# Optimization experiments

Measured on AMD Instinct MI355X. Metric: run time of the kernel, lower is better.

The kernel has to match this reference:

```python
import math
import jax, jax.numpy as jnp
from jax import lax
import numpy as np

D_MODEL = 2048
BATCH = 1
SEQ = 16384
DEPTH = 2

EPS = 1e-6
D_MIX = D_MODEL
GDN_HEADS = 8
GDN_DK = 128
GDN_DV = 128
GDN_CONV = 4
GDN_CHUNK = 64
MLA_HEADS = 4
MLA_Q_RANK = 448
MLA_KV_RANK = 128
MLA_NOPE = 128
MLA_ROPE = 64
MLA_DV = 128
MLA_BLOCK = 128
ROPE_THETA = 10000.0
SWA_HEADS = 8
SWA_KV_HEADS = 2
SWA_DH = 64
SWA_WINDOW = 128
D_FF = 5632
FFN_CONV = 3

GDN_QK = GDN_HEADS * GDN_DK
GDN_V = GDN_HEADS * GDN_DV
MLA_OUT = MLA_HEADS * MLA_DV
SWA_OUT = SWA_HEADS * SWA_DH
SWA_KV = SWA_KV_HEADS * SWA_DH
IN_SIZES = (GDN_QK, GDN_QK, GDN_V, GDN_V, GDN_HEADS, GDN_HEADS,
            MLA_Q_RANK, MLA_KV_RANK, MLA_ROPE,
            SWA_OUT, SWA_KV, SWA_KV)
D_IN = int(sum(IN_SIZES))
IN_SPLITS = tuple(int(s) for s in np.cumsum(IN_SIZES)[:-1])
N_MOD = 6


def rmsnorm(x, w):
    xf = x.astype(jnp.float32)
    y = xf * lax.rsqrt(jnp.mean(xf * xf, axis=-1, keepdims=True) + EPS)
    return (y * w.astype(jnp.float32)).astype(x.dtype)


def l2norm(x):
    xf = x.astype(jnp.float32)
    return xf * lax.rsqrt(jnp.sum(xf * xf, axis=-1, keepdims=True) + EPS)


def causal_dwconv(x, w):
    K = w.shape[0]
    S = x.shape[1]
    xp = jnp.pad(x, ((0, 0), (K - 1, 0), (0, 0)))
    return sum(xp[:, j:j + S] * w[j] for j in range(K))


def rope(x, positions):
    half = x.shape[-1] // 2
    inv = ROPE_THETA ** (-jnp.arange(half, dtype=jnp.float32) / half)
    ang = positions.astype(jnp.float32)[..., None, None] * inv
    cos, sin = jnp.cos(ang), jnp.sin(ang)
    xf = x.astype(jnp.float32)
    x1, x2 = xf[..., :half], xf[..., half:]
    return jnp.concatenate([x1 * cos - x2 * sin, x2 * cos + x1 * sin], axis=-1).astype(x.dtype)


def alibi_slopes(n):
    return 2.0 ** (-8.0 * (jnp.arange(n, dtype=jnp.float32) + 1.0) / n)


def gated_delta_rule_chunked(q, k, v, g, beta):
    B, S, H, DK = q.shape
    DV = v.shape[-1]
    C = GDN_CHUNK
    N = S // C

    def chunks(t):
        t = t.astype(jnp.float32).reshape((B, N, C, H) + t.shape[3:])
        return jnp.moveaxis(t, 3, 1)

    q = chunks(q) * (DK ** -0.5)
    k = chunks(k)
    v = chunks(v)
    beta = chunks(beta)
    gc = jnp.cumsum(chunks(g), axis=-1)
    incl = jnp.tril(jnp.ones((C, C), bool))
    strict = jnp.tril(jnp.ones((C, C), bool), -1)
    diff = gc[..., :, None] - gc[..., None, :]
    decay = jnp.where(incl, jnp.exp(jnp.where(incl, diff, 0.0)), 0.0)
    k_beta = k * beta[..., None]
    kk = jnp.einsum('bhnid,bhnjd->bhnij', k_beta, k)
    a_mat = jnp.eye(C, dtype=jnp.float32) + jnp.where(strict, kk * decay, 0.0)
    u = lax.linalg.triangular_solve(a_mat, v * beta[..., None], left_side=True, lower=True,
                                    unit_diagonal=True)
    w = lax.linalg.triangular_solve(a_mat, k_beta * jnp.exp(gc)[..., None], left_side=True,
                                    lower=True, unit_diagonal=True)
    qk = jnp.einsum('bhnid,bhnjd->bhnij', q, k) * decay
    q_dec = q * jnp.exp(gc)[..., None]
    k_tail = k * jnp.exp(gc[..., -1:] - gc)[..., None]
    g_tot = jnp.exp(gc[..., -1])
    xs = tuple(jnp.moveaxis(t, 2, 0) for t in (u, w, qk, q_dec, k_tail, g_tot))

    def step(state, inp):
        u_n, w_n, qk_n, qd_n, kt_n, gt_n = inp
        v_new = u_n - jnp.einsum('bhck,bhkv->bhcv', w_n, state)
        o_n = (jnp.einsum('bhck,bhkv->bhcv', qd_n, state)
               + jnp.einsum('bhij,bhjv->bhiv', qk_n, v_new))
        state = state * gt_n[..., None, None] + jnp.einsum('bhck,bhcv->bhkv', kt_n, v_new)
        return state, o_n

    s0 = jnp.zeros((B, H, DK, DV), jnp.float32)
    _, o = lax.scan(step, s0, xs)
    return o.transpose(1, 0, 3, 2, 4).reshape(B, S, H, DV)


def gdn_mixer(q, k, v, z, a, b, conv_w, a_log, dt_bias, norm_w):
    B, S, _ = q.shape
    qkv = jax.nn.silu(causal_dwconv(jnp.concatenate([q, k, v], axis=-1), conv_w))
    q, k, v = jnp.split(qkv, (GDN_QK, 2 * GDN_QK), axis=-1)
    q = l2norm(q.reshape(B, S, GDN_HEADS, GDN_DK))
    k = l2norm(k.reshape(B, S, GDN_HEADS, GDN_DK))
    v = v.reshape(B, S, GDN_HEADS, GDN_DV)
    g = -jnp.exp(a_log.astype(jnp.float32)) * jax.nn.softplus(
        a.astype(jnp.float32) + dt_bias.astype(jnp.float32))
    beta = jax.nn.sigmoid(b.astype(jnp.float32))
    o = gated_delta_rule_chunked(q, k, v, g, beta)
    o = rmsnorm(o, norm_w) * jax.nn.silu(z.astype(jnp.float32).reshape(B, S, GDN_HEADS, GDN_DV))
    return o.reshape(B, S, GDN_V).astype(z.dtype)


def mla_mixer(c_q, c_kv, k_rope_raw, positions, q_norm_w, w_uq, kv_norm_w, w_ukv):
    B, S, _ = c_q.shape
    H = MLA_HEADS
    dqk = MLA_NOPE + MLA_ROPE
    q = (rmsnorm(c_q, q_norm_w) @ w_uq).reshape(B, S, H, dqk)
    q = jnp.concatenate([q[..., :MLA_NOPE], rope(q[..., MLA_NOPE:], positions)], axis=-1)
    q = q * (dqk ** -0.5)
    kv = (rmsnorm(c_kv, kv_norm_w) @ w_ukv).reshape(B, S, H, MLA_NOPE + MLA_DV)
    k_nope, v = kv[..., :MLA_NOPE], kv[..., MLA_NOPE:]
    k_pe = rope(k_rope_raw[:, :, None, :], positions)
    k = jnp.concatenate([k_nope, jnp.broadcast_to(k_pe, (B, S, H, MLA_ROPE))], axis=-1)
    nb = S // MLA_BLOCK
    q_blocks = q.reshape(B, nb, MLA_BLOCK, H, dqk).transpose(1, 0, 2, 3, 4)
    key_idx = jnp.arange(S)

    def block(args):
        qb, n = args
        s = jnp.einsum('bqhd,bkhd->bhqk', qb, k).astype(jnp.float32)
        q_idx = n * MLA_BLOCK + jnp.arange(MLA_BLOCK)
        s = jnp.where(key_idx[None, :] <= q_idx[:, None], s, -jnp.inf)
        p = jax.nn.softmax(s, axis=-1).astype(v.dtype)
        return jnp.einsum('bhqk,bkhd->bqhd', p, v)

    out = lax.map(block, (q_blocks, jnp.arange(nb)))
    return out.transpose(1, 0, 2, 3, 4).reshape(B, S, MLA_OUT)


def swa_mixer(q, k, v, sinks):
    B, S, _ = q.shape
    W = SWA_WINDOW
    nb = S // W
    G = SWA_HEADS // SWA_KV_HEADS
    qb = q.reshape(B, nb, W, SWA_KV_HEADS, G, SWA_DH)
    kb = k.reshape(B, nb, W, SWA_KV_HEADS, SWA_DH)
    vb = v.reshape(B, nb, W, SWA_KV_HEADS, SWA_DH)

    def with_prev(t):
        prev = jnp.concatenate([jnp.zeros_like(t[:, :1]), t[:, :-1]], axis=1)
        return jnp.concatenate([prev, t], axis=2)

    kk, vv = with_prev(kb), with_prev(vb)
    s = jnp.einsum('bnqhgd,bnkhd->bnhgqk', qb, kk).astype(jnp.float32) * (SWA_DH ** -0.5)
    qi = jnp.arange(W)[:, None]
    kj = jnp.arange(2 * W)[None, :]
    dist = (qi + W - kj).astype(jnp.float32)
    key_pos = jnp.arange(nb)[:, None] * W - W + kj
    valid = ((dist >= 0) & (dist < W))[None] & (key_pos >= 0)[:, None, :]
    slopes = alibi_slopes(SWA_HEADS).reshape(SWA_KV_HEADS, G)
    s = s - slopes[:, :, None, None] * dist
    s = jnp.where(valid[None, :, None, None], s, -jnp.inf)
    sink = jnp.broadcast_to(sinks.astype(jnp.float32).reshape(SWA_KV_HEADS, G)[:, :, None, None],
                            s.shape[:-1] + (1,))
    p = jax.nn.softmax(jnp.concatenate([s, sink], axis=-1), axis=-1)[..., :-1]
    o = jnp.einsum('bnhgqk,bnkhd->bnqhgd', p.astype(v.dtype), vv)
    return o.reshape(B, S, SWA_OUT)


def setup_inputs(seed: int = 0) -> dict:
    key = jax.random.key(seed)
    ks = jax.random.split(key, 24)
    f32 = jnp.float32
    L = DEPTH

    def nrm(k, shape, scale):
        return jax.random.normal(k, shape, f32) * scale

    def gain(k, shape):
        return 1.0 + 0.05 * jax.random.normal(k, shape, f32)

    x = nrm(ks[0], (BATCH, SEQ, D_MODEL), 1.0)
    c = nrm(ks[1], (BATCH, D_MODEL), 1.0)
    start = jax.random.randint(ks[2], (BATCH, 1), 0, 1024, jnp.int32)
    positions = start + jnp.arange(SEQ, dtype=jnp.int32)[None, :]
    dt = jnp.exp(jax.random.uniform(ks[11], (L, GDN_HEADS), f32, math.log(1e-3), math.log(1e-1)))
    return {
        'x': x,
        'c': c,
        'positions': positions,
        'ada_w': nrm(ks[3], (L, D_MODEL, N_MOD * D_MODEL), 0.5 * D_MODEL ** -0.5),
        'ada_b': nrm(ks[4], (L, N_MOD * D_MODEL), 0.02),
        'mix_pre_norm': gain(ks[5], (L, D_MODEL)),
        'mix_post_norm': gain(ks[6], (L, D_MODEL)),
        'w_in': nrm(ks[7], (L, D_MODEL, D_IN), D_MODEL ** -0.5),
        'w_out': nrm(ks[8], (L, D_MIX, D_MODEL), D_MIX ** -0.5),
        'gdn_conv': nrm(ks[9], (L, GDN_CONV, 2 * GDN_QK + GDN_V), GDN_CONV ** -0.5),
        'gdn_a_log': jnp.log(jax.random.uniform(ks[10], (L, GDN_HEADS), f32, 1.0, 16.0)),
        'gdn_dt_bias': dt + jnp.log(-jnp.expm1(-dt)),
        'gdn_norm': gain(ks[12], (L, GDN_DV)),
        'mla_q_norm': gain(ks[13], (L, MLA_Q_RANK)),
        'mla_w_uq': nrm(ks[14], (L, MLA_Q_RANK, MLA_HEADS * (MLA_NOPE + MLA_ROPE)), MLA_Q_RANK ** -0.5),
        'mla_kv_norm': gain(ks[15], (L, MLA_KV_RANK)),
        'mla_w_ukv': nrm(ks[16], (L, MLA_KV_RANK, MLA_HEADS * (MLA_NOPE + MLA_DV)), MLA_KV_RANK ** -0.5),
        'swa_sinks': nrm(ks[17], (L, SWA_HEADS), 1.0),
        'ffn_pre_norm': gain(ks[18], (L, D_MODEL)),
        'ffn_post_norm': gain(ks[19], (L, D_MODEL)),
        'ffn_w_up': nrm(ks[20], (L, D_MODEL, 2 * D_FF), D_MODEL ** -0.5),
        'ffn_conv': nrm(ks[21], (L, FFN_CONV, 2 * D_FF), FFN_CONV ** -0.5),
        'ffn_conv_b': nrm(ks[22], (L, 2 * D_FF), 0.02),
        'ffn_w_down': nrm(ks[23], (L, D_FF, D_MODEL), D_FF ** -0.5),
    }


# ... rest of the reference not shown
```

## Files before the change

### kernel.hip

```cpp
#include <hip/hip_runtime.h>
#include <hip/hip_cooperative_groups.h>
#include <cstdio>
#include <cstdint>
namespace cg = cooperative_groups;

#define DI __device__ __forceinline__
typedef unsigned short bf16_t;
typedef short bf16x8 __attribute__((ext_vector_type(8)));
typedef float f32x2 __attribute__((ext_vector_type(2)));
typedef float f32x4 __attribute__((ext_vector_type(4)));
typedef float f32x16 __attribute__((ext_vector_type(16)));
typedef unsigned u32x2 __attribute__((ext_vector_type(2)));
typedef unsigned u32x4 __attribute__((ext_vector_type(4)));
typedef __bf16 bf2_t __attribute__((ext_vector_type(2)));

constexpr int S_ = 16384, D_ = 2048, DINP = 5632, DFF = 5632, DFF2 = 11264;
constexpr int NT = 512;
constexpr float EPS = 1e-6f;
constexpr float LOG2E = 1.4426950408889634f;

constexpr size_t OFF_CTRL = 0;
constexpr size_t OFF_MODP = 4096;
constexpr size_t OFF_XBAR = OFF_MODP + (size_t)2 * 16 * 12288 * 4;
constexpr size_t OFF_W = 2097152;
// ... 26 lines not shown
              C_BKR = 4688, C_CQ = 4752, C_CK = 5264, C_CV = 5392;

__constant__ double kInvFreq2Pi[32] = {
    0.15915494309189535, 0.11934937021124886, 0.08949940160889101, 0.06711508300522726, 0.050329212104487035, 0.03774158471741977,
    0.0283021958306234, 0.02122365276477766, 0.015915494309189534, 0.011934937021124886, 0.008949940160889102, 0.006711508300522725,
    0.005032921210448704, 0.003774158471741977, 0.00283021958306234, 0.0021223652764777662, 0.0015915494309189536, 0.0011934937021124885,
    0.0008949940160889102, 0.0006711508300522726, 0.0005032921210448703, 0.00037741584717419774, 0.00028302195830623395, 0.0002122365276477766,
    0.00015915494309189535, 0.00011934937021124886, 8.949940160889102e-05, 6.711508300522725e-05, 5.0329212104487035e-05, 3.774158471741978e-05,
    2.8302195830623396e-05, 2.122365276477766e-05};

struct Params {
  const float* x; const float* c; const int* pos;
  const float *ada_w, *ada_b, *mix_pre, *mix_post, *w_in, *w_out, *gdn_conv, *gdn_a_log, *gdn_dt_bias, *gdn_norm, *mla_q_norm, *mla_w_uq,
      *mla_kv_norm, *mla_w_ukv, *swa_sinks, *ffn_pre, *ffn_post, *ffn_w_up, *ffn_conv, *ffn_conv_b, *ffn_w_down;
  float* out; char* ws;
};

DI unsigned pack2(float lo, float hi) { f32x2 v = {lo, hi}; bf2_t b = __builtin_convertvector(v, bf2_t); return __builtin_bit_cast(unsigned, b); }
DI bf16_t f2bf(float x) { return (bf16_t)(pack2(x, 0.f) & 0xffffu); }
DI float bflo(unsigned u) { return __uint_as_float(u << 16); }
DI float bfhi(unsigned u) { return __uint_as_float(u & 0xffff0000u); }
DI void unpack8(const u32x4& v, float* f) { f[0] = bflo(v.x); f[1] = bfhi(v.x); f[2] = bflo(v.y); f[3] = bfhi(v.y); f[4] = bflo(v.z); f[5] = bfhi(v.z); f[6] = bflo(v.w); f[7] = bfhi(v.w); }
DI bf16x8 pack8(float a0, float a1, float a2, float a3, float a4, float a5, float a6, float a7) {
  u32x4 p = {pack2(a0, a1), pack2(a2, a3), pack2(a4, a5), pack2(a6, a7)}; return __builtin_bit_cast(bf16x8, p); }
DI float silu_f(float x) { return x * __builtin_amdgcn_rcpf(1.f + __expf(-x)); }
DI float wave_sum(float v) { v += __shfl_xor(v, 32); v += __shfl_xor(v, 16); v += __shfl_xor(v, 8); v += __shfl_xor(v, 4); v += __shfl_xor(v, 2); v += __shfl_xor(v, 1); return v; }
DI int opaque_tid() { int t = threadIdx.x; asm volatile("" : "+v"(t)); return t; }
DI float xhalf_max(float v) { const auto r = __builtin_amdgcn_permlane32_swap(__float_as_uint(v), __float_as_uint(v), false, false); return fmaxf(__uint_as_float(r[0]), __uint_as_float(r[1])); }
DI int crow(int r, int h) { return (r & 3) + 8 * (r >> 2) + 4 * h; }
DI int perm32(int k) { return 8 * ((k >> 2) & 3) + 4 * (k >> 4) + (k & 3); }
#define MFMA32(a, b, c) __builtin_amdgcn_mfma_f32_32x32x16_bf16((a), (b), (c), 0, 0, 0)
#define MFMA16(a, b, c) __builtin_amdgcn_mfma_f32_16x16x32_bf16((a), (b), (c), 0, 0, 0)

template <class Epi>
DI void gemm_tile(const bf16_t* __restrict__ A, int lda, const bf16_t* __restrict__ Bt, int ldb, int K, int m0, int n0, char* smem, const Epi& epi) {
  const int tid = opaque_tid(), lane = tid & 63, w = tid >> 6, wm = w >> 2, wn = w & 3, lq = lane & 31, h = lane >> 5;
  f32x16 acc[2][4];
#pragma unroll
  for (int i = 0; i < 2; ++i)
#pragma unroll
    for (int j = 0; j < 4; ++j)
#pragma unroll
      for (int r = 0; r < 16; ++r) acc[i][j][r] = 0.f;
  const int r0 = tid >> 3, c0 = tid & 7;
  const bf16_t* ag = A + (size_t)(m0 + r0) * lda + c0 * 8;
  const bf16_t* bg = Bt + (size_t)(n0 + r0) * ldb + c0 * 8;
  const int wofs = r0 * 128 + ((c0 ^ ((r0 >> 1) & 7)) << 4);
  char* sA = smem; char* sB = smem + 65536;
  u32x4 ra0[4], rb0[4], ra1[4], rb1[4];
  const int nk = K >> 6, swz = (lane >> 1) & 7;
  const int aoff = (64 * wn + lq) * 128, boff = (128 * wm + lq) * 128;
#define GLOAD(RA, RB, KT) { _Pragma("unroll") for (int i = 0; i < 4; ++i) { RA[i] = *(const u32x4*)(ag + (size_t)(KT) * 64 + (size_t)i * 64 * lda); RB[i] = *(const u32x4*)(bg + (size_t)(KT) * 64 + (size_t)i * 64 * ldb); } }
#define LWRITE(RA, RB, ST) { _Pragma("unroll") for (int i = 0; i < 4; ++i) { *(u32x4*)(sA + (ST) * 32768 + wofs + i * 8192) = RA[i]; *(u32x4*)(sB + (ST) * 32768 + wofs + i * 8192) = RB[i]; } }
#define KSTEP(ST, RA, RB, KN) { const char* cA = sA + (ST) * 32768; const char* cB = sB + (ST) * 32768; char* dA = sA + (1 - (ST)) * 32768; char* dB = sB + (1 - (ST)) * 32768; \
    const bf16_t* agn = ag + (size_t)(KN) * 64; const bf16_t* bgn = bg + (size_t)(KN) * 64; \
    _Pragma("unroll") for (int s = 0; s < 4; ++s) { const int co = (((2 * s + h) ^ swz) << 4); bf16x8 fa[2], fb[4]; \
      _Pragma("unroll") for (int ni = 0; ni < 2; ++ni) fa[ni] = *(const bf16x8*)(cB + aoff + ni * 4096 + co); \
      _Pragma("unroll") for (int mi = 0; mi < 4; ++mi) fb[mi] = *(const bf16x8*)(cA + boff + mi * 4096 + co); \
      *(u32x4*)(dA + wofs + s * 8192) = RA[s]; *(u32x4*)(dB + wofs + s * 8192) = RB[s]; \
      RA[s] = *(const u32x4*)(agn + (size_t)s * 64 * lda); RB[s] = *(const u32x4*)(bgn + (size_t)s * 64 * ldb); \
      _Pragma("unroll") for (int ni = 0; ni < 2; ++ni) _Pragma("unroll") for (int mi = 0; mi < 4; ++mi) acc[ni][mi] = MFMA32(fa[ni], fb[mi], acc[ni][mi]); \
      __builtin_amdgcn_sched_barrier(0); } }
  const int kl = nk - 1;
  GLOAD(ra0, rb0, 0);
  GLOAD(ra1, rb1, (1 < kl ? 1 : kl));
  LWRITE(ra0, rb0, 0);
  GLOAD(ra0, rb0, (2 < kl ? 2 : kl));
  __syncthreads();
  for (int kt = 0; kt < nk; kt += 2) {
    KSTEP(0, ra1, rb1, (kt + 3 < kl ? kt + 3 : kl));
    __syncthreads();
    if (kt + 1 < nk) {
      KSTEP(1, ra0, rb0, (kt + 4 < kl ? kt + 4 : kl));
      __syncthreads();
    }
  }
#undef GLOAD
#undef LWRITE
#undef KSTEP
#pragma unroll
  for (int ni = 0; ni < 2; ++ni)
#pragma unroll
    for (int mi = 0; mi < 4; ++mi)
#pragma unroll
      for (int rg = 0; rg < 4; ++rg) {
        const int m = m0 + 128 * wm + 32 * mi + lq, n = n0 + 64 * wn + 32 * ni + 8 * rg + 4 * h;
        epi(m, n, acc[ni][mi][4 * rg], acc[ni][mi][4 * rg + 1], acc[ni][mi][4 * rg + 2], acc[ni][mi][4 * rg + 3]);
      }
}

template <class Epi>
DI void gemm_tile_s(const bf16_t* __restrict__ A, int lda, const bf16_t* __restrict__ Bt, int ldb, int K, int m0, int n0, char* smem, const Epi& epi) {
  const int tid = opaque_tid(), lane = tid & 63, w = tid >> 6, wm = w >> 2, wn = w & 3, lq = lane & 31, h = lane >> 5;
  f32x16 acc[2][4];
#pragma unroll
  for (int i = 0; i < 2; ++i)
#pragma unroll
    for (int j = 0; j < 4; ++j)
#pragma unroll
      for (int r = 0; r < 16; ++r) acc[i][j][r] = 0.f;
  const int r0 = tid >> 3, c0 = tid & 7;
  const bf16_t* ag = A + (size_t)(m0 + r0) * lda + c0 * 8;
  const bf16_t* bg = Bt + (size_t)(n0 + r0) * ldb + c0 * 8;
  const int wofs = r0 * 128 + ((c0 ^ ((r0 >> 1) & 7)) << 4);
  char* sA = smem; char* sB = smem + 32768;
  u32x4 ra[4], rb[4];
#pragma unroll
  for (int i = 0; i < 4; ++i) { ra[i] = *(const u32x4*)(ag + (size_t)i * 64 * lda); rb[i] = *(const u32x4*)(bg + (size_t)i * 64 * ldb); }
#pragma unroll
  for (int i = 0; i < 4; ++i) { *(u32x4*)(sA + wofs + i * 8192) = ra[i]; *(u32x4*)(sB + wofs + i * 8192) = rb[i]; }
  __syncthreads();
  const int nk = K >> 6, swz = (lane >> 1) & 7;
  const int aoff = (64 * wn + lq) * 128, boff = (128 * wm + lq) * 128;
  for (int kt = 0; kt < nk; ++kt) {
    const char* cA = sA + (kt & 1) * 65536; const char* cB = sB + (kt & 1) * 65536;
    const bool more = (kt + 1 < nk);
    if (more) { ag += 64; bg += 64;
#pragma unroll
      for (int i = 0; i < 4; ++i) { ra[i] = *(const u32x4*)(ag + (size_t)i * 64 * lda); rb[i] = *(const u32x4*)(bg + (size_t)i * 64 * ldb); } }
#pragma unroll
    for (int s = 0; s < 4; ++s) {
      const int co = (((2 * s + h) ^ swz) << 4);
      bf16x8 fa[2], fb[4];
#pragma unroll
      for (int ni = 0; ni < 2; ++ni) fa[ni] = *(const bf16x8*)(cB + aoff + ni * 4096 + co);
#pragma unroll
      for (int mi = 0; mi < 4; ++mi) fb[mi] = *(const bf16x8*)(cA + boff + mi * 4096 + co);
#pragma unroll
      for (int ni = 0; ni < 2; ++ni)
#pragma unroll
        for (int mi = 0; mi < 4; ++mi) acc[ni][mi] = MFMA32(fa[ni], fb[mi], acc[ni][mi]);
    }
    if (more) { char* dA = sA + ((kt + 1) & 1) * 65536; char* dB = sB + ((kt + 1) & 1) * 65536;
#pragma unroll
      for (int i = 0; i < 4; ++i) { *(u32x4*)(dA + wofs + i * 8192) = ra[i]; *(u32x4*)(dB + wofs + i * 8192) = rb[i]; } }
    __syncthreads();
  }
#pragma unroll
  for (int ni = 0; ni < 2; ++ni)
#pragma unroll
    for (int mi = 0; mi < 4; ++mi)
#pragma unroll
      for (int rg = 0; rg < 4; ++rg) {
        const int m = m0 + 128 * wm + 32 * mi + lq, n = n0 + 64 * wn + 32 * ni + 8 * rg + 4 * h;
        epi(m, n, acc[ni][mi][4 * rg], acc[ni][mi][4 * rg + 1], acc[ni][mi][4 * rg + 2], acc[ni][mi][4 * rg + 3]);
      }
}

DI void tile_coord(int t, int npn, int& pm, int& pn) { const int g = t / (16 * npn), r = t % (16 * npn); pn = r >> 4; pm = g * 16 + (r & 15); }

struct EpiProj { bf16_t* proj; float* ab;
  DI void operator()(int m, int n, float v0, float v1, float v2, float v3) const {
    u32x2 pk = {pack2(v0, v1), pack2(v2, v3)}; *(u32x2*)(proj + (size_t)m * DINP + n) = pk;
    if (n >= C_AA && n < C_AA + 16) { f32x4 v = {v0, v1, v2, v3}; *(f32x4*)(ab + (size_t)m * 16 + (n - C_AA)) = v; } } };
struct EpiF32 { float* out; int ldc;
  DI void operator()(int m, int n, float v0, float v1, float v2, float v3) const { f32x4 v = {v0, v1, v2, v3}; *(f32x4*)(out + (size_t)m * ldc + n) = v; } };
struct EpiBf { bf16_t* out; int ldc;
  DI void operator()(int m, int n, float v0, float v1, float v2, float v3) const { u32x2 pk = {pack2(v0, v1), pack2(v2, v3)}; *(u32x2*)(out + (size_t)m * ldc + n) = pk; } };
struct EpiMlaQ { float* qraw; const float* rs; int m0;
  DI void operator()(int m, int n, float v0, float v1, float v2, float v3) const { const float r = rs[m - m0]; f32x4 v = {v0 * r, v1 * r, v2 * r, v3 * r}; *(f32x4*)(qraw + (size_t)m * 768 + n) = v; } };
struct EpiMlaKV { bf16_t* kmla; bf16_t* vt; const float* rs; int m0;
  DI void operator()(int m, int n, float v0, float v1, float v2, float v3) const {
    const float r = rs[m - m0]; const int hd = n >> 8, wi = n & 255;
    if (wi < 128) { u32x2 pk = {pack2(v0 * r, v1 * r), pack2(v2 * r, v3 * r)}; *(u32x2*)(kmla + ((size_t)hd * S_ + m) * 192 + wi) = pk; }
    else { bf16_t* p = vt + ((size_t)hd * 128 + (wi - 128)) * S_ + m; p[0] = f2bf(v0 * r); p[S_] = f2bf(v1 * r); p[2 * (size_t)S_] = f2bf(v2 * r); p[3 * (size_t)S_] = f2bf(v3 * r); } } };

template <class Epi>
DI void gemm_phase(const bf16_t* A, int lda, const bf16_t* Bt, int ldb, int K, int npm, int npn, char* smem, const Epi& epi) {
  if (gridDim.x == 256 && npm == 64) {
    const int b = blockIdx.x, pm = 8 * (b & 7) + ((b >> 3) & 7), pj = b >> 6;
    for (int pn = pj; pn < npn; pn += 4) gemm_tile(A, lda, Bt, ldb, K, pm * 256, pn * 256, smem, epi);
  } else {
    for (int t = blockIdx.x; t < npm * npn; t += gridDim.x) { int pm, pn; tile_coord(t, npn, pm, pn); gemm_tile(A, lda, Bt, ldb, K, pm * 256, pn * 256, smem, epi); }
  }
}

DI void mod_item(const Params& P, int item) {
  const int tid = opaque_tid(); const int l = item / 96, r = item % 96, ks = r / 6, nc = r % 6;
  const int n = nc * 2048 + tid * 4;
  const float* wp = P.ada_w + ((size_t)l * 2048 + ks * 128) * 12288 + n;
  f32x4 acc = {0.f, 0.f, 0.f, 0.f};
#pragma unroll 8
  for (int k = 0; k < 128; ++k) { const float cv = P.c[ks * 128 + k]; const float ca = silu_f(cv); const f32x4 wv = *(const f32x4*)(wp + (size_t)k * 12288); acc += wv * ca; }
  float* modp = (float*)(P.ws + OFF_MODP);
  *(f32x4*)(modp + ((size_t)l * 16 + ks) * 12288 + n) = acc;
}
DI void convert_tile(const float* __restrict__ src, int K, int N, bf16_t* __restrict__ dst, int tk, int tn, const float* rowscale, char* smem) {
  float* sm = (float*)smem; const int tid = opaque_tid(); const int k0 = tk * 64, n0 = tn * 256;
  { const int r = tid >> 6, c4 = tid & 63; const int n = n0 + 4 * c4;
    f32x4 v[8];
#pragma unroll
    for (int i = 0; i < 8; ++i) { v[i] = (f32x4){0.f, 0.f, 0.f, 0.f}; if (n < N) v[i] = *(const f32x4*)(src + (size_t)(k0 + r + 8 * i) * N + n); }
#pragma unroll
    for (int i = 0; i < 8; ++i) { const int kk = r + 8 * i; if (rowscale) v[i] *= rowscale[k0 + kk];
      sm[kk * 257 + 4 * c4 + 0] = v[i].x; sm[kk * 257 + 4 * c4 + 1] = v[i].y; sm[kk * 257 + 4 * c4 + 2] = v[i].z; sm[kk * 257 + 4 * c4 + 3] = v[i].w; } }
  __syncthreads();
  { const int n = tid >> 1, kh = tid & 1;
#pragma unroll
    for (int j = 0; j < 4; ++j) { float f[8];
#pragma unroll
      for (int i = 0; i < 8; ++i) f[i] = sm[(32 * kh + 8 * j + i) * 257 + n];
      u32x4 pk = {pack2(f[0], f[1]), pack2(f[2], f[3]), pack2(f[4], f[5]), pack2(f[6], f[7])};
      *(u32x4*)(dst + (size_t)(n0 + n) * K + k0 + 32 * kh + 8 * j) = pk; } }
  __syncthreads();
}
constexpr int CV_T0 = 32 * 22, CV_T1 = CV_T0 + 32 * 8, CV_T2 = CV_T1 + 32 * 44, CV_T3 = CV_T2 + 88 * 8, CV_T4 = CV_T3 + 7 * 3, CV_T5 = CV_T4 + 2 * 4;
DI void convert_item(const Params& P, int l, int it, char* smem) {
  char* wb = P.ws + OFF_W;
  if (it < CV_T0) convert_tile(P.w_in + (size_t)l * 2048 * 5520, 2048, 5520, (bf16_t*)(wb + W_IN), it / 22, it % 22, nullptr, smem);
  else if (it < CV_T1) { it -= CV_T0; convert_tile(P.w_out + (size_t)l * 2048 * 2048, 2048, 2048, (bf16_t*)(wb + W_OUT), it / 8, it % 8, nullptr, smem); }
  else if (it < CV_T2) { it -= CV_T1; convert_tile(P.ffn_w_up + (size_t)l * 2048 * 11264, 2048, 11264, (bf16_t*)(wb + W_UP), it / 44, it % 44, nullptr, smem); }
  else if (it < CV_T3) { it -= CV_T2; convert_tile(P.ffn_w_down + (size_t)l * 5632 * 2048, 5632, 2048, (bf16_t*)(wb + W_DOWN), it / 8, it % 8, nullptr, smem); }
  else if (it < CV_T4) { it -= CV_T3; convert_tile(P.mla_w_uq + (size_t)l * 448 * 768, 448, 768, (bf16_t*)(wb + W_UQ), it / 3, it % 3, P.mla_q_norm + l * 448, smem); }
  else { it -= CV_T4; convert_tile(P.mla_w_ukv + (size_t)l * 128 * 1024, 128, 1024, (bf16_t*)(wb + W_UKV), it / 4, it % 4, P.mla_kv_norm + l * 128, smem); }
}

DI float mod_val(const float* modp_l, const float* ada_b_l, int idx) { float s = ada_b_l[idx];
#pragma unroll
  for (int k = 0; k < 16; ++k) s += modp_l[(size_t)k * 12288 + idx]; return s; }
DI void rownorm_phase(const Params& P, const float* xin, const bf16_t* yin, float* xout, bf16_t* hout, int lg, int gate_idx, const float* w_post,
                      int lh, int scale_idx, int shift_idx, const float* w_pre, char* smem) {
  float* A1 = (float*)smem; float* A2 = A1 + 2048; float* B2 = A2 + 2048;
  const int tid = opaque_tid(), lane = tid & 63, w = tid >> 6;
  const float* modp = (const float*)(P.ws + OFF_MODP);
  for (int cidx = tid; cidx < 2048; cidx += NT) {
    if (yin) A1[cidx] = mod_val(modp + (size_t)lg * 16 * 12288, P.ada_b + (size_t)lg * 12288, gate_idx * 2048 + cidx) * w_post[cidx];
    if (hout) { A2[cidx] = w_pre[cidx] * (1.f + mod_val(modp + (size_t)lh * 16 * 12288, P.ada_b + (size_t)lh * 12288, scale_idx * 2048 + cidx));
      B2[cidx] = mod_val(modp + (size_t)lh * 16 * 12288, P.ada_b + (size_t)lh * 12288, shift_idx * 2048 + cidx); }
  }
  __syncthreads();
  for (int row = blockIdx.x * 8 + w; row < S_; row += gridDim.x * 8) {
    f32x4 xv[8];
#pragma unroll
    for (int j = 0; j < 8; ++j) xv[j] = *(const f32x4*)(xin + (size_t)row * 2048 + (j * 64 + lane) * 4);
    if (yin) {
      f32x4 yv[8]; float ss = 0.f;
#pragma unroll
      for (int j = 0; j < 8; ++j) { const u32x2 yb = *(const u32x2*)(yin + (size_t)row * 2048 + (j * 64 + lane) * 4); yv[j] = (f32x4){bflo(yb.x), bfhi(yb.x), bflo(yb.y), bfhi(yb.y)};
        ss += yv[j].x * yv[j].x + yv[j].y * yv[j].y + yv[j].z * yv[j].z + yv[j].w * yv[j].w; }
      ss = wave_sum(ss); const float r = rsqrtf(ss * (1.f / 2048.f) + EPS);
#pragma unroll
      for (int j = 0; j < 8; ++j) { const f32x4 a = *(const f32x4*)(A1 + (j * 64 + lane) * 4); xv[j] += a * (yv[j] * r); }
    }
    if (yin || xout != xin) {
#pragma unroll
      for (int j = 0; j < 8; ++j) *(f32x4*)(xout + (size_t)row * 2048 + (j * 64 + lane) * 4) = xv[j];
    }
    if (hout) {
      float ss = 0.f;
#pragma unroll
      for (int j = 0; j < 8; ++j) ss += xv[j].x * xv[j].x + xv[j].y * xv[j].y + xv[j].z * xv[j].z + xv[j].w * xv[j].w;
      ss = wave_sum(ss); const float r = rsqrtf(ss * (1.f / 2048.f) + EPS);
#pragma unroll
      for (int j = 0; j < 8; ++j) { const f32x4 a = *(const f32x4*)(A2 + (j * 64 + lane) * 4), b = *(const f32x4*)(B2 + (j * 64 + lane) * 4);
        const f32x4 hv = xv[j] * r * a + b; u32x2 pk = {pack2(hv.x, hv.y), pack2(hv.z, hv.w)};
        *(u32x2*)(hout + (size_t)row * 2048 + (j * 64 + lane) * 4) = pk; }
    }
  }
  __syncthreads();
}

DI void mla_q_tile(const Params& P, int pm, int pn, char* smem) {
  const bf16_t* proj = (const bf16_t*)(P.ws + OFF_PROJ); const int tid = opaque_tid(), m0 = pm * 256; float* rs = (float*)(smem + 131072);
  { const int row = tid >> 1, half = tid & 1; const bf16_t* p = proj + (size_t)(m0 + row) * DINP + C_BCQ + half * 224; float ss = 0.f;
    for (int i = 0; i < 28; ++i) { const u32x4 v = *(const u32x4*)(p + i * 8); float f[8]; unpack8(v, f);
#pragma unroll
      for (int e = 0; e < 8; ++e) ss += f[e] * f[e]; }
    ss += __shfl_xor(ss, 1); if (half == 0) rs[row] = rsqrtf(ss * (1.f / 448.f) + EPS); }
  EpiMlaQ epi{(float*)(P.ws + OFF_QRAW), rs, m0};
  gemm_tile_s(proj + C_BCQ, DINP, (const bf16_t*)(P.ws + OFF_W + W_UQ), 448, 448, m0, pn * 256, smem, epi);
  __syncthreads();
}
DI void mla_kv_tile(const Params& P, int pm, int pn, char* smem) {
  const bf16_t* proj = (const bf16_t*)(P.ws + OFF_PROJ); const int tid = opaque_tid(), m0 = pm * 256; float* rs = (float*)(smem + 131072);
  { const int row = tid >> 1, half = tid & 1; const bf16_t* p = proj + (size_t)(m0 + row) * DINP + C_BCKV + half * 64; float ss = 0.f;
#pragma unroll
    for (int i = 0; i < 8; ++i) { const u32x4 v = *(const u32x4*)(p + i * 8); float f[8]; unpack8(v, f);
#pragma unroll
      for (int e = 0; e < 8; ++e) ss += f[e] * f[e]; }
    ss += __shfl_xor(ss, 1); if (half == 0) rs[row] = rsqrtf(ss * (1.f / 128.f) + EPS); }
  bf16_t* kmla = (bf16_t*)(P.ws + OFF_KMLA);
  EpiMlaKV epi{kmla, (bf16_t*)(P.ws + OFF_VT), rs, m0};
  gemm_tile_s(proj + C_BCKV, DINP, (const bf16_t*)(P.ws + OFF_W + W_UKV), 128, 128, m0, pn * 256, smem, epi);
  if (pn == 0) {
    for (int i = 0; i < 16; ++i) { const int idx = tid + NT * i, row = idx >> 5, pi = idx & 31, m = m0 + row;
      const float x1 = bflo((unsigned)proj[(size_t)m * DINP + C_BKR + pi]), x2 = bflo((unsigned)proj[(size_t)m * DINP + C_BKR + 32 + pi]);
      double fr = (double)P.pos[m] * kInvFreq2Pi[pi]; fr -= floor(fr); const float ff = (float)fr;
      const float sn = __builtin_amdgcn_sinf(ff), cs = __builtin_amdgcn_cosf(ff);
      const bf16_t o1 = f2bf(x1 * cs - x2 * sn), o2 = f2bf(x2 * cs + x1 * sn);
#pragma unroll
      for (int hd = 0; hd < 4; ++hd) { bf16_t* kp = kmla + ((size_t)hd * S_ + m) * 192 + 128; kp[pi] = o1; kp[32 + pi] = o2; } }
  }
  __syncthreads();
}

DI void gdn_prep_item(const Params& P, int l, int n, int hh, char* smem) {
  const int tid = opaque_tid(), lane = tid & 63, w = tid >> 6, lq = lane & 31, h = lane >> 5;
  const bf16_t* proj = (const bf16_t*)(P.ws + OFF_PROJ); const float* ab = (const float*)(P.ws + OFF_AB);
  char* kb16 = smem; char* qb16 = smem + 17408;
  float* kf = (float*)(smem + 34816); float* vf = kf + 8192; float* Lm = vf + 8192; float* gcs = Lm + 4096;
  const size_t tile = (size_t)hh * 256 + n; const int t0 = n * 64;
  bf16_t* Wp = (bf16_t*)(P.ws + OFF_WP) + tile * 8192; bf16_t* Qd = (bf16_t*)(P.ws + OFF_QD) + tile * 8192;
  bf16_t* Kt = (bf16_t*)(P.ws + OFF_KT) + tile * 8192; bf16_t* Zt = (bf16_t*)(P.ws + OFF_ZT) + tile * 8192;
  bf16_t* QK = (bf16_t*)(P.ws + OFF_QK) + tile * 4096; bf16_t* Ut = (bf16_t*)(P.ws + OFF_UT) + tile * 8192;
  if (w == 0) {
    const int t = lane; const float a_raw = ab[(size_t)(t0 + t) * 16 + hh], b_raw = ab[(size_t)(t0 + t) * 16 + 8 + hh];
    const float Aa = __expf(P.gdn_a_log[l * 8 + hh]); const float xb = a_raw + P.gdn_dt_bias[l * 8 + hh];
    const float ex = __expf(fminf(xb, 20.f));
    const float sp = xb > 20.f ? xb : (ex < 0.01f ? ex * (1.f - ex * (0.5f - ex * (1.f / 3.f))) : __logf(1.f + ex));
    float g = -Aa * sp;
#pragma unroll
    for (int d = 1; d < 64; d <<= 1) { const float v = __shfl_up(g, d); if (lane >= d) g += v; }
    const float bt = __builtin_amdgcn_rcpf(1.f + __expf(-b_raw)), eg = __expf(g); gcs[t] = g; gcs[64 + t] = bt; gcs[128 + t] = eg; gcs[192 + t] = bt * eg;
    if (t == 63) ((float*)(P.ws + OFF_GTOT))[tile] = eg;
  }
  __syncthreads();
  {
    const int t = tid >> 3, part = tid & 7, tabs = t0 + t;
    const float gct = gcs[t], egct = gcs[128 + t], ktl = __expf(gcs[63] - gct);
    const int pjt = 32 * (t >> 5) + perm32(t & 31);
#pragma unroll
    for (int X = 0; X < 3; ++X) {
      const int cb = X * 1024 + hh * 128 + part * 16;
// ... 620 lines not shown
```

Before: 6.620 ms.

## Add software-pipelined 256x256 GEMM path with direct global-to-LDS loads

Adds a new GEMM mainloop that stages tiles straight from global memory into swizzled LDS with global_load_lds, double-buffers by half-tiles, and interleaves the LDS reads, MFMA issue and next-stage loads under explicit waitcnt and barrier control. It also prefetches the next tile's first stages before the current tile's epilogue. The main GEMM dispatch uses this path when leading dimensions equal K and K is a multiple of 128, aiming to hide memory latency better than the old tile loop. It adds a large hand-scheduled code path with many barriers and the risk of subtle synchronisation bugs, and it inserts an opaque asm barrier on the row index in the projection epilogue.

```diff
diff --git a/kernel.hip b/kernel.hip
--- a/kernel.hip
+++ b/kernel.hip
@@ -202,7 +202,8 @@
 struct EpiProj { bf16_t* proj; float* ab;
   DI void operator()(int m, int n, float v0, float v1, float v2, float v3) const {
     u32x2 pk = {pack2(v0, v1), pack2(v2, v3)}; *(u32x2*)(proj + (size_t)m * DINP + n) = pk;
-    if (n >= C_AA && n < C_AA + 16) { f32x4 v = {v0, v1, v2, v3}; *(f32x4*)(ab + (size_t)m * 16 + (n - C_AA)) = v; } } };
+    if (n >= C_AA && n < C_AA + 16) { int mm = m; asm volatile("" : "+v"(mm));
+      f32x4 v = {v0, v1, v2, v3}; *(f32x4*)(ab + (size_t)mm * 16 + (n - C_AA)) = v; } } };
 struct EpiF32 { float* out; int ldc;
   DI void operator()(int m, int n, float v0, float v1, float v2, float v3) const { f32x4 v = {v0, v1, v2, v3}; *(f32x4*)(out + (size_t)m * ldc + n) = v; } };
 struct EpiBf { bf16_t* out; int ldc;
@@ -215,10 +216,158 @@
     if (wi < 128) { u32x2 pk = {pack2(v0 * r, v1 * r), pack2(v2 * r, v3 * r)}; *(u32x2*)(kmla + ((size_t)hd * S_ + m) * 192 + wi) = pk; }
     else { bf16_t* p = vt + ((size_t)hd * 128 + (wi - 128)) * S_ + m; p[0] = f2bf(v0 * r); p[S_] = f2bf(v1 * r); p[2 * (size_t)S_] = f2bf(v2 * r); p[3 * (size_t)S_] = f2bf(v3 * r); } } };
 
+
+namespace pg8 {
+#define PG8_LAS __attribute__((address_space(3)))
+constexpr int BM = 256, BK = 64, HALF = 128, HTB = HALF * BK * 2  , STAGE_BYTES = 8 * HTB;
+DI int lds_byte(int r, int c) { const int st = (r >> 4) * 2 + (c >> 5), rr = r & 15, cc = c & 31, ob = rr * 64 + cc * 2; return st * 1024 + (ob ^ (((ob >> 9) & 1) << 5)); }
+DI void stage_rc(int b, int& R, int& C) { const int st = b / 1024, sb = b % 1024, swz = sb ^ (((sb >> 9) & 1) << 5); R = (st >> 1) * 16 + swz / 64; C = (st & 1) * 32 + (swz % 64) / 2; }
+DI int perm32(int rho) { const int n = rho >> 4, i = rho & 15; return 8 * (i >> 2) + 4 * n + (i & 3); }
+struct Unit { int pm, pn; };
+struct Gemm { const bf16_t* A; const bf16_t* Bt; int M, N, K; };
+struct XcdOrder { int pm, pj, npn;
+  DI bool next(int i, Unit& u) const { const int pn = pj + 4 * i; if (pn >= npn) return false; u.pm = pm; u.pn = pn; return true; }
+  DI void a_ready(const Unit&) const {}
+  DI void done(const Unit&) const {} };
+template <class E> struct EpiAdapt { static constexpr bool PERM = false, AFTER_DRAIN = false; const E& e;
+  DI void operator()(const f32x4 (&acc)[2][2][4][2], const Unit& u, int wr, int wc, int fr, int fq) const {
+#pragma unroll
+    for (int ai = 0; ai < 2; ++ai)
+#pragma unroll
+      for (int m = 0; m < 4; ++m)
+#pragma unroll
+        for (int bj = 0; bj < 2; ++bj)
+#pragma unroll
+          for (int n = 0; n < 2; ++n) { const f32x4 v = acc[ai][bj][m][n];
+            e(u.pm * BM + ai * HALF + wr * 64 + m * 16 + fr, u.pn * BM + bj * HALF + wc * 32 + n * 16 + 4 * fq, v.x, v.y, v.z, v.w); } } };
+template <class Epi, class Sched, bool ALIGN_EPI = false, bool SP2 = false>
+__device__ __forceinline__ void gemm_phase(PG8_LAS unsigned char* lds, const Gemm g, const Sched& S, const Epi& E) {
+    const int tid = opaque_tid(), wid = __builtin_amdgcn_readfirstlane(tid >> 6), lane = tid & 63, wr = wid >> 2, wc = wid & 3, fr = lane & 15, fq = lane >> 4;
+    const int K = g.K, nt = K / BK;
+    unsigned voffA[2], voffB[2];
+#pragma unroll
+    for (int i = 0; i < 2; ++i) { int R, C; stage_rc(tid * 16 + i * 8192, R, C); const int Rb = Epi::PERM ? ((R & ~31) + perm32(R & 31)) : R;
+        voffA[i] = (unsigned)(R * K + C) * 2u; voffB[i] = (unsigned)(Rb * K + C) * 2u; }
+    const size_t kstep = (size_t)(BK * 2);
+    const size_t hstep = (size_t)HALF * K * 2;
+    const size_t tstep = 2 * hstep;
+    const unsigned ldsw = (unsigned)wid * 1024u;
+    const int aoff = lds_byte(wr * 64 + fr, fq * 8), boff = lds_byte(wc * 32 + fr, fq * 8);
+#define PG8_SA(b, h) (((b) * 2 + (h)) * HTB)
+#define PG8_SB(b, h) ((4 + (b) * 2 + (h)) * HTB)
+#define PG8_STAGE(bufoff, gbase, voff) do { _Pragma("unroll") for (int _i = 0; _i < 2; ++_i) \
+        __builtin_amdgcn_global_load_lds((const unsigned*)((const char*)(gbase) + (voff)[_i]), (PG8_LAS unsigned*)(lds + (bufoff) + ldsw + _i * 8192), 16, 0, 0); } while (0)
+#define PG8_LDA(dst, b, h) do { _Pragma("unroll") for (int m = 0; m < 4; ++m) _Pragma("unroll") for (int k = 0; k < 2; ++k) dst[m][k] = *(const PG8_LAS bf16x8*)(lds + PG8_SA(b, h) + aoff + m * 2048 + k * 1024); } while (0)
+#define PG8_LDB(dst, b, h) do { _Pragma("unroll") for (int n = 0; n < 2; ++n) _Pragma("unroll") for (int k = 0; k < 2; ++k) dst[n][k] = *(const PG8_LAS bf16x8*)(lds + PG8_SB(b, h) + boff + n * 2048 + k * 1024); } while (0)
+#define PG8_MMA(ai, bj, At, Bt) do { __builtin_amdgcn_s_setprio(1); _Pragma("unroll") for (int m = 0; m < 4; ++m) _Pragma("unroll") for (int n = 0; n < 2; ++n) _Pragma("unroll") for (int k = 0; k < 2; ++k) \
+        acc[ai][bj][m][n] = __builtin_amdgcn_mfma_f32_16x16x32_bf16(Bt[n][k], At[m][k], acc[ai][bj][m][n], 0, 0, 0); __builtin_amdgcn_s_setprio(0); } while (0)
+#define PG8_WAIT_V(n) asm volatile("s_waitcnt vmcnt(" #n ")" ::: "memory")
+#define PG8_WAIT_L(n) asm volatile("s_waitcnt lgkmcnt(" #n ")" ::: "memory")
+#define PG8_BAR __builtin_amdgcn_s_barrier()
+#define PG8_SCHED __builtin_amdgcn_sched_barrier(0)
+    Unit cur, nxt; int ui = 0;
+    if (!S.next(0, cur)) return;
+    f32x4 acc[2][2][4][2];
+#pragma unroll
+    for (int a = 0; a < 2; ++a)
+#pragma unroll
+        for (int b = 0; b < 2; ++b)
+#pragma unroll
+            for (int m = 0; m < 4; ++m)
+#pragma unroll
+                for (int n = 0; n < 2; ++n) acc[a][b][m][n] = (f32x4){0.f, 0.f, 0.f, 0.f};
+    bf16x8 At[4][2], B0[2][2], B1[2][2];
+    const char* cA = (const char*)g.A + (size_t)cur.pm * tstep; const char* cB = (const char*)g.Bt + (size_t)cur.pn * tstep;
+    S.a_ready(cur);
+    if constexpr (SP2) {
+        PG8_STAGE(PG8_SB(0, 0), cB, voffB); PG8_STAGE(PG8_SB(0, 1), cB + hstep, voffB); PG8_STAGE(PG8_SA(0, 0), cA, voffA); PG8_STAGE(PG8_SA(0, 1), cA + hstep, voffA);
+        if (wr == 1) PG8_BAR;
+        PG8_WAIT_V(2); PG8_BAR;
+        PG8_STAGE(PG8_SB(1, 0), cB + kstep, voffB); PG8_STAGE(PG8_SA(1, 0), cA + kstep, voffA); PG8_STAGE(PG8_SB(1, 1), cB + hstep + kstep, voffB);
+        PG8_WAIT_V(6); PG8_BAR;
+    } else {
+        PG8_STAGE(PG8_SB(0, 0), cB, voffB); PG8_STAGE(PG8_SA(0, 0), cA, voffA); PG8_STAGE(PG8_SB(0, 1), cB + hstep, voffB); PG8_STAGE(PG8_SA(0, 1), cA + hstep, voffA);
+        if (wr == 1) PG8_BAR;
+        PG8_WAIT_V(4); PG8_BAR;
+        PG8_STAGE(PG8_SB(1, 0), cB + kstep, voffB); PG8_STAGE(PG8_SA(1, 0), cA + kstep, voffA); PG8_STAGE(PG8_SB(1, 1), cB + hstep + kstep, voffB);
+        PG8_WAIT_V(6); PG8_BAR;
+    }
+    for (;;) {
+        const bool has_next = S.next(ui + 1, nxt);
+        const char* nA = has_next ? (const char*)g.A + (size_t)nxt.pm * tstep : cA; const char* nB = has_next ? (const char*)g.Bt + (size_t)nxt.pn * tstep : cB;
+        for (int t = 0; t < nt; t += 2) {
+            const bool last = (t == nt - 2);
+            const char* a1 = cA + (size_t)(t + 1) * kstep;
+            const char* a2 = last ? nA : cA + (size_t)(t + 2) * kstep; const char* b2 = last ? nB : cB + (size_t)(t + 2) * kstep;
+            const char* a3 = a2 + kstep; const char* b3 = b2 + kstep;
+            if (last && has_next) S.a_ready(nxt);
+            if constexpr (SP2) {
+            PG8_LDB(B0, 0, 0); PG8_LDB(B1, 0, 1); PG8_SCHED; PG8_LDA(At, 0, 0); PG8_STAGE(PG8_SA(1, 1), a1 + hstep, voffA);
+            PG8_WAIT_V(8); PG8_WAIT_L(0); PG8_BAR; PG8_MMA(0, 0, At, B0); PG8_MMA(0, 1, At, B1); PG8_BAR; PG8_SCHED;
+            PG8_LDA(At, 0, 1); PG8_STAGE(PG8_SB(0, 0), b2, voffB); PG8_STAGE(PG8_SB(0, 1), b2 + hstep, voffB); PG8_STAGE(PG8_SA(0, 0), a2, voffA);
+            PG8_WAIT_V(8); PG8_WAIT_L(0); PG8_BAR; PG8_MMA(1, 0, At, B0); PG8_MMA(1, 1, At, B1); PG8_BAR; PG8_SCHED;
+            PG8_LDB(B0, 1, 0); PG8_LDB(B1, 1, 1); PG8_SCHED; PG8_LDA(At, 1, 0); PG8_STAGE(PG8_SA(0, 1), a2 + hstep, voffA);
+            PG8_WAIT_V(8); PG8_WAIT_L(0); PG8_BAR; PG8_MMA(0, 0, At, B0); PG8_MMA(0, 1, At, B1); PG8_BAR; PG8_SCHED;
+            PG8_LDA(At, 1, 1); PG8_STAGE(PG8_SB(1, 0), b3, voffB); PG8_STAGE(PG8_SB(1, 1), b3 + hstep, voffB); PG8_STAGE(PG8_SA(1, 0), a3, voffA);
+            PG8_WAIT_V(8); PG8_WAIT_L(0); PG8_BAR; PG8_MMA(1, 0, At, B0); PG8_MMA(1, 1, At, B1); PG8_BAR; PG8_SCHED;
+            } else {
+            PG8_LDB(B0, 0, 0); PG8_SCHED; PG8_LDA(At, 0, 0); PG8_STAGE(PG8_SA(1, 1), a1 + hstep, voffA);
+            PG8_WAIT_L(8); PG8_BAR; PG8_WAIT_L(0); PG8_MMA(0, 0, At, B0); PG8_BAR; PG8_SCHED;
+            PG8_LDB(B1, 0, 1); PG8_STAGE(PG8_SB(0, 0), b2, voffB);
+            PG8_BAR; PG8_WAIT_L(0); PG8_MMA(0, 1, At, B1); PG8_BAR;
+            PG8_LDA(At, 0, 1); PG8_STAGE(PG8_SA(0, 0), a2, voffA);
+            PG8_BAR; PG8_WAIT_L(0); PG8_MMA(1, 0, At, B0); PG8_BAR; PG8_SCHED;
+            PG8_STAGE(PG8_SB(0, 1), b2 + hstep, voffB);
+            PG8_WAIT_V(6); PG8_BAR; PG8_MMA(1, 1, At, B1); PG8_BAR;
+            PG8_LDB(B0, 1, 0); PG8_SCHED; PG8_LDA(At, 1, 0); PG8_STAGE(PG8_SA(0, 1), a2 + hstep, voffA);
+            PG8_WAIT_L(8); PG8_BAR; PG8_WAIT_L(0); PG8_MMA(0, 0, At, B0); PG8_BAR; PG8_SCHED;
+            PG8_LDB(B1, 1, 1); PG8_STAGE(PG8_SB(1, 0), b3, voffB);
+            PG8_BAR; PG8_WAIT_L(0); PG8_MMA(0, 1, At, B1); PG8_BAR;
+            PG8_LDA(At, 1, 1); PG8_STAGE(PG8_SA(1, 0), a3, voffA);
+            PG8_BAR; PG8_WAIT_L(0); PG8_MMA(1, 0, At, B0); PG8_BAR; PG8_SCHED;
+            PG8_STAGE(PG8_SB(1, 1), b3 + hstep, voffB);
+            PG8_WAIT_V(6); PG8_BAR; PG8_MMA(1, 1, At, B1); PG8_BAR;
+            }
+        }
+        if constexpr (ALIGN_EPI) { if (wr == 0) PG8_BAR; }
+        if constexpr (!Epi::AFTER_DRAIN) { E(acc, cur, wr, wc, fr, fq); S.done(cur); }
+        if (!has_next) break;
+#pragma unroll
+        for (int a = 0; a < 2; ++a)
+#pragma unroll
+            for (int b = 0; b < 2; ++b)
+#pragma unroll
+                for (int m = 0; m < 4; ++m)
+#pragma unroll
+                    for (int n = 0; n < 2; ++n) acc[a][b][m][n] = (f32x4){0.f, 0.f, 0.f, 0.f};
+        cur = nxt; cA = nA; cB = nB; ++ui;
+        if constexpr (ALIGN_EPI) { if (wr == 1) PG8_BAR; }
+    }
+    PG8_WAIT_V(0);
+    if constexpr (!ALIGN_EPI) { if (wr == 0) PG8_BAR; }
+    PG8_BAR;
+    if constexpr (Epi::AFTER_DRAIN) { E.fused(acc, cur, wr, wc, fr, fq, lds, wid, lane); S.done(cur); }
+#undef PG8_SA
+#undef PG8_SB
+#undef PG8_STAGE
+#undef PG8_LDA
+#undef PG8_LDB
+#undef PG8_MMA
+#undef PG8_WAIT_V
+#undef PG8_WAIT_L
+#undef PG8_BAR
+#undef PG8_SCHED
+}
+}
+
 template <class Epi>
 DI void gemm_phase(const bf16_t* A, int lda, const bf16_t* Bt, int ldb, int K, int npm, int npn, char* smem, const Epi& epi) {
   if (gridDim.x == 256 && npm == 64) {
     const int b = blockIdx.x, pm = 8 * (b & 7) + ((b >> 3) & 7), pj = b >> 6;
+    if (lda == K && ldb == K && (K & 127) == 0) {
+      const pg8::Gemm g{A, Bt, npm * 256, npn * 256, K}; const pg8::XcdOrder ord{pm, pj, npn}; const pg8::EpiAdapt<Epi> ea{epi};
+      pg8::gemm_phase(( __attribute__((address_space(3))) unsigned char*)smem, g, ord, ea);
+    } else
     for (int pn = pj; pn < npn; pn += 4) gemm_tile(A, lda, Bt, ldb, K, pm * 256, pn * 256, smem, epi);
   } else {
     for (int t = blockIdx.x; t < npm * npn; t += gridDim.x) { int pm, pn; tile_coord(t, npn, pm, pn); gemm_tile(A, lda, Bt, ldb, K, pm * 256, pn * 256, smem, epi); }
```

Measured after the change: 6.062 ms. 1.09x faster.
